# Kernel optimization log

Hardware: AMD Instinct MI355X
Metric: run time of the kernel (lower is better)

Reference implementation:

```python
import jax, jax.numpy as jnp
from jax import lax
import numpy as np

D_MODEL = 1024
BATCH = 8
SEQ = 4096
DEPTH = 1

MEM_LEN = 256
D_MIX = D_MODEL
DSA_HEADS = 8
DSA_HEAD_DIM = 64
IDX_HEADS = 8
IDX_DIM = 32
TOPK_MAX = 256
Q_BLOCK = 128
GLA_HEADS = 4
GLA_DK = 64
GLA_DV = 128
GLA_GATE_RANK = 16
GLA_GATE_TEMP = 16.0
GLA_CHUNK = 64
ROPE_THETA = 500000.0
ROPE_FRACTION = 4
XATTN_HEADS = 4
XATTN_HEAD_DIM = D_MODEL // XATTN_HEADS
PEER_N_KEYS = 128
PEER_N_EXPERTS = PEER_N_KEYS * PEER_N_KEYS
PEER_HEADS = 8
PEER_D_KEY = 256
PEER_TOPK = 16
PEER_BLOCK = 128
LN_EPS = 1e-5
RMS_EPS = 1e-6
DEEPNORM_ALPHA = (2.0 * DEPTH) ** 0.25
DEEPNORM_BETA = (8.0 * DEPTH) ** -0.25
IN_SPLITS = (
    DSA_HEADS * DSA_HEAD_DIM,
    DSA_HEADS * DSA_HEAD_DIM,
    DSA_HEADS * DSA_HEAD_DIM,
    IDX_HEADS * IDX_DIM,
    IDX_DIM,
    IDX_HEADS,
    GLA_HEADS * GLA_DK,
    GLA_HEADS * GLA_DK,
    GLA_HEADS * GLA_DV,
    GLA_GATE_RANK,
    GLA_HEADS * GLA_DV,
)
IN_IS_VALUE = (False, False, True, False, False, False, False, False, True, False, False)
IN_WIDTH = sum(IN_SPLITS)


def layer_norm(x, g, b):
    xf = x.astype(jnp.float32)
    mu = jnp.mean(xf, axis=-1, keepdims=True)
    var = jnp.mean(jnp.square(xf - mu), axis=-1, keepdims=True)
    return ((xf - mu) * lax.rsqrt(var + LN_EPS) * g.astype(jnp.float32) + b.astype(jnp.float32)).astype(x.dtype)


def rms_norm(x, g):
    xf = x.astype(jnp.float32)
    return xf * lax.rsqrt(jnp.mean(jnp.square(xf), axis=-1, keepdims=True) + RMS_EPS) * g.astype(jnp.float32)


def rotary_partial(x, positions):
    d = x.shape[-1]
    r = d // ROPE_FRACTION
    half = r // 2
    inv_freq = ROPE_THETA ** (-jnp.arange(half, dtype=jnp.float32) / half)
    ang = positions.astype(jnp.float32)[..., None] * inv_freq
    cos = jnp.cos(ang)[:, :, None, :]
    sin = jnp.sin(ang)[:, :, None, :]
    xf = x.astype(jnp.float32)
    x1, x2, x_pass = xf[..., :half], xf[..., half:r], xf[..., r:]
    out = jnp.concatenate([x1 * cos - x2 * sin, x2 * cos + x1 * sin, x_pass], axis=-1)
    return out.astype(x.dtype)


def dsa_attention(q, k, v, q_idx, k_idx, w_idx):
    B, S = q.shape[0], q.shape[1]
    n_sel = min(TOPK_MAX, S // 4)
    nb = S // Q_BLOCK

    def to_blocks(a):
        return jnp.moveaxis(a.reshape((B, nb, Q_BLOCK) + a.shape[2:]), 1, 0)

    k_idx_f = k_idx.astype(jnp.float32)
    key_pos = jnp.arange(S)
    b_ix = jnp.arange(B)[:, None, None]
    idx_scale = IDX_DIM ** -0.5
    w_scale = IDX_HEADS ** -0.5
    attn_scale = DSA_HEAD_DIM ** -0.5

    def block(args):
        blk, qb, qib, wb = args
        q_pos = blk * Q_BLOCK + jnp.arange(Q_BLOCK)
        causal = key_pos[None, :] <= q_pos[:, None]
        dots = jnp.einsum('bqhd,bsd->bqhs', qib.astype(jnp.float32), k_idx_f) * idx_scale
        score = jnp.einsum('bqh,bqhs->bqs', wb.astype(jnp.float32) * w_scale, jax.nn.relu(dots))
        score = jnp.where(causal[None], score, -jnp.inf)
        _, sel = lax.top_k(score, n_sel)
        valid = sel <= q_pos[None, :, None]
        k_sel = k[b_ix, sel]
        v_sel = v[b_ix, sel]
        logits = jnp.einsum('bqhd,bqkhd->bqhk', qb.astype(jnp.float32), k_sel.astype(jnp.float32)) * attn_scale
        logits = jnp.where(valid[:, :, None, :], logits, -jnp.inf)
        p = jax.nn.softmax(logits, axis=-1)
        return jnp.einsum('bqhk,bqkhd->bqhd', p.astype(v.dtype), v_sel)

    outs = lax.map(block, (jnp.arange(nb), to_blocks(q), to_blocks(q_idx), to_blocks(w_idx)))
    return jnp.moveaxis(outs, 0, 1).reshape(B, S, DSA_HEADS * DSA_HEAD_DIM)


def gla_chunked(q, k, v, log_a):
    B, S, H, dk = q.shape
    dv = v.shape[-1]
    C = GLA_CHUNK
    N = S // C

    def chunks(a):
        return a.astype(jnp.float32).reshape(B, N, C, H, a.shape[-1]).transpose(0, 3, 1, 2, 4)

    qc = chunks(q) * dk ** -0.5
    kc, vc, ac = chunks(k), chunks(v), chunks(log_a)
    bcum = jnp.cumsum(ac, axis=3)
    b_last = bcum[:, :, :, -1:, :]
    q_dec = qc * jnp.exp(bcum)
    k_inv = kc * jnp.exp(-bcum)
    k_to_end = kc * jnp.exp(b_last - bcum)
    causal = jnp.tril(jnp.ones((C, C), dtype=bool))
    attn = jnp.where(causal, jnp.einsum('bhncd,bhnsd->bhncs', q_dec, k_inv), 0.0)
    o_intra = jnp.einsum('bhncs,bhnse->bhnce', attn, vc)
    chunk_kv = jnp.einsum('bhnsd,bhnse->bhnde', k_to_end, vc)
    chunk_decay = jnp.exp(b_last[:, :, :, 0, :])

    def step(state, inp):
        decay, kv = inp
        return decay[..., None] * state + kv, state

    init = jnp.zeros((B, H, dk, dv), jnp.float32)
    _, prev = lax.scan(step, init, (jnp.moveaxis(chunk_decay, 2, 0), jnp.moveaxis(chunk_kv, 2, 0)))
    prev = jnp.moveaxis(prev, 0, 2)
    o_inter = jnp.einsum('bhncd,bhnde->bhnce', q_dec, prev)
    return (o_intra + o_inter).transpose(0, 2, 3, 1, 4).reshape(B, S, H, dv)


def hybrid_mixer(x, positions, w_in, gate_up, gate_bias, norm_g, w_out):
    B, S, _ = x.shape
    proj = jnp.einsum('bsd,de->bse', x, w_in)
    splits = np.cumsum(IN_SPLITS)[:-1].tolist()
    (q, k, v, q_idx, k_idx, w_idx, g_q, g_k, g_v, g_lr, g_r) = jnp.split(proj, splits, axis=-1)

    def heads(a, n):
        return a.reshape(B, S, n, a.shape[-1] // n)

    q = rotary_partial(heads(q, DSA_HEADS), positions)
    k = rotary_partial(heads(k, DSA_HEADS), positions)
    q_idx = rotary_partial(heads(q_idx, IDX_HEADS), positions)
    k_idx = rotary_partial(k_idx[:, :, None, :], positions)[:, :, 0, :]
    y_dsa = dsa_attention(q, k, heads(v, DSA_HEADS), q_idx, k_idx, w_idx)

    log_a = jax.nn.log_sigmoid((g_lr @ gate_up + gate_bias).astype(jnp.float32)) / GLA_GATE_TEMP
    o = gla_chunked(heads(g_q, GLA_HEADS), heads(g_k, GLA_HEADS), heads(g_v, GLA_HEADS),
                    log_a.reshape(B, S, GLA_HEADS, GLA_DK))
    o = rms_norm(o, norm_g).reshape(B, S, GLA_HEADS * GLA_DV).astype(x.dtype)
    y_gla = o * jax.nn.silu(g_r)

    y = jnp.concatenate([y_dsa, y_gla], axis=-1)
    return y @ w_out


def memory_cross_attention(x, mem, w_q, w_k, w_v, w_o):
    B, S, _ = x.shape
    M = mem.shape[1]
    q = (x @ w_q).reshape(B, S, XATTN_HEADS, XATTN_HEAD_DIM)
    k = (mem @ w_k).reshape(B, M, XATTN_HEADS, XATTN_HEAD_DIM)
    v = (mem @ w_v).reshape(B, M, XATTN_HEADS, XATTN_HEAD_DIM)
    logits = jnp.einsum('bshd,bmhd->bhsm', q.astype(jnp.float32), k.astype(jnp.float32)) * XATTN_HEAD_DIM ** -0.5
    p = jax.nn.softmax(logits, axis=-1).astype(v.dtype)
    o = jnp.einsum('bhsm,bmhd->bshd', p, v).reshape(B, S, D_MODEL)
    return o @ w_o


def peer(x, w_query, sub_keys_1, sub_keys_2, expert_down, expert_up):
    B, S, D = x.shape
    half = PEER_D_KEY // 2
    q = (x @ w_query).reshape(B, S, PEER_HEADS, PEER_D_KEY).astype(jnp.float32)
    s1 = jnp.einsum('bshd,nd->bshn', q[..., :half], sub_keys_1.astype(jnp.float32))
    s2 = jnp.einsum('bshd,nd->bshn', q[..., half:], sub_keys_2.astype(jnp.float32))
    v1, i1 = lax.top_k(s1, PEER_TOPK)
    v2, i2 = lax.top_k(s2, PEER_TOPK)
    n_cand = PEER_TOPK * PEER_TOPK
    cand = (v1[..., :, None] + v2[..., None, :]).reshape(B, S, PEER_HEADS, n_cand)
    cand_idx = (i1[..., :, None] * PEER_N_KEYS + i2[..., None, :]).reshape(B, S, PEER_HEADS, n_cand)
    top_s, pos = lax.top_k(cand, PEER_TOPK)
    experts = jnp.take_along_axis(cand_idx, pos, axis=-1)
    gates = jax.nn.softmax(top_s, axis=-1)

    T = B * S
    nb = T // PEER_BLOCK
    hk = PEER_HEADS * PEER_TOPK
    xb = x.reshape(nb, PEER_BLOCK, D)
    eb = experts.reshape(nb, PEER_BLOCK, hk)
    gb = gates.reshape(nb, PEER_BLOCK, hk)

    def block(args):
        xt, et, gt = args
        u = expert_down[et]
        act = jax.nn.gelu(jnp.einsum('td,tkd->tk', xt, u).astype(jnp.float32), approximate=False)
        vv = expert_up[et]
        return jnp.einsum('tk,tkd->td', (gt * act).astype(xt.dtype), vv)

    y = lax.map(block, (xb, eb, gb))
    return y.reshape(B, S, D)


def setup_inputs(seed: int = 0) -> dict:
    key = jax.random.key(seed)
    ks = jax.random.split(key, 24)
    f32 = jnp.float32
    nrm = lambda k, shape, scale: jax.random.normal(k, shape, f32) * scale
    col_scale = jnp.concatenate([jnp.full((n,), DEEPNORM_BETA if is_v else 1.0, f32)
                                 for n, is_v in zip(IN_SPLITS, IN_IS_VALUE)])
    return {
        "x": nrm(ks[0], (BATCH, SEQ, D_MODEL), 1.0),
        "positions": jnp.broadcast_to(jnp.arange(SEQ, dtype=jnp.int32)[None, :], (BATCH, SEQ)),
        "mem": nrm(ks[1], (BATCH, MEM_LEN, D_MODEL), 1.0),
        "w_in": nrm(ks[2], (DEPTH, D_MODEL, IN_WIDTH), D_MODEL ** -0.5) * col_scale,
        "gla_gate_up": nrm(ks[3], (DEPTH, GLA_GATE_RANK, GLA_HEADS * GLA_DK), GLA_GATE_RANK ** -0.5),
        "gla_gate_bias": nrm(ks[4], (DEPTH, GLA_HEADS * GLA_DK), 0.1),
        "gla_norm_g": 1.0 + nrm(ks[5], (DEPTH, GLA_DV), 0.01),
        "w_out": nrm(ks[6], (DEPTH, D_MIX, D_MODEL), D_MIX ** -0.5) * DEEPNORM_BETA,
        "ln_mix_g": 1.0 + nrm(ks[7], (DEPTH, D_MODEL), 0.01),
        "ln_mix_b": nrm(ks[8], (DEPTH, D_MODEL), 0.01),
        "xattn_w_q": nrm(ks[9], (DEPTH, D_MODEL, D_MODEL), D_MODEL ** -0.5),
        "xattn_w_k": nrm(ks[10], (DEPTH, D_MODEL, D_MODEL), D_MODEL ** -0.5),
        "xattn_w_v": nrm(ks[11], (DEPTH, D_MODEL, D_MODEL), D_MODEL ** -0.5) * DEEPNORM_BETA,
        "xattn_w_o": nrm(ks[12], (DEPTH, D_MODEL, D_MODEL), D_MODEL ** -0.5) * DEEPNORM_BETA,
        "ln_mem_g": 1.0 + nrm(ks[13], (DEPTH, D_MODEL), 0.01),
        "ln_mem_b": nrm(ks[14], (DEPTH, D_MODEL), 0.01),
        "peer_w_query": nrm(ks[15], (DEPTH, D_MODEL, PEER_HEADS * PEER_D_KEY), D_MODEL ** -0.5),
        "peer_sub_keys_1": nrm(ks[16], (DEPTH, PEER_N_KEYS, PEER_D_KEY // 2), (PEER_D_KEY // 2) ** -0.5),
        "peer_sub_keys_2": nrm(ks[17], (DEPTH, PEER_N_KEYS, PEER_D_KEY // 2), (PEER_D_KEY // 2) ** -0.5),
        "peer_expert_down": nrm(ks[18], (DEPTH, PEER_N_EXPERTS, D_MODEL), D_MODEL ** -0.5),
        "peer_expert_up": nrm(ks[19], (DEPTH, PEER_N_EXPERTS, D_MODEL), PEER_HEADS ** -0.5) * DEEPNORM_BETA,
        "ln_ffn_g": 1.0 + nrm(ks[20], (DEPTH, D_MODEL), 0.01),
        "ln_ffn_b": nrm(ks[21], (DEPTH, D_MODEL), 0.01),
    }


def reference(x, positions, mem, w_in, gla_gate_up, gla_gate_bias, gla_norm_g, w_out,
              ln_mix_g, ln_mix_b, xattn_w_q, xattn_w_k, xattn_w_v, xattn_w_o, ln_mem_g, ln_mem_b,
              peer_w_query, peer_sub_keys_1, peer_sub_keys_2, peer_expert_down, peer_expert_up,
              ln_ffn_g, ln_ffn_b):
# ... rest of the reference not shown
```

## Files before the change

### kernel.hip

```cpp
#include <hip/hip_runtime.h>
#include <hip/hip_cooperative_groups.h>
#include <cstdio>
#include <cmath>
namespace cg = cooperative_groups;

#define DI __device__ __forceinline__
typedef short bf16x8 __attribute__((ext_vector_type(8)));
typedef short bf16x4 __attribute__((ext_vector_type(4)));
typedef float f32x16 __attribute__((ext_vector_type(16)));
typedef float f32x4 __attribute__((ext_vector_type(4)));
typedef unsigned u32x4 __attribute__((ext_vector_type(4)));
typedef unsigned u32x2 __attribute__((ext_vector_type(2)));
typedef unsigned short u16;
typedef __bf16 bf2_t __attribute__((ext_vector_type(2)));
typedef float f2_t __attribute__((ext_vector_type(2)));

#define MFMA(a, b, c) __builtin_amdgcn_mfma_f32_32x32x16_bf16((a), (b), (c), 0, 0, 0)

constexpr int T_ = 32768;
constexpr int S_ = 4096;
constexpr int TMW = 2368;
constexpr int TM_Q = 0, TM_K = 512, TM_QI = 1024, TM_KI = 1280, TM_WI = 1312, TM_GLR = 1320, TM_GQ = 1344, TM_GK = 1600, TM_GR = 1856;
constexpr int PROJ_N = 3456;
constexpr float ALPHA = 1.189207115002721f;
constexpr size_t MiB = 1024 * 1024;

constexpr size_t OFF_XB = 0;
constexpr size_t OFF_EXD = 64 * MiB;
constexpr size_t OFF_EXU = 96 * MiB;
constexpr size_t OFF_WIN = 128 * MiB;
constexpr size_t OFF_WOUT = OFF_WIN + (size_t)PROJ_N * 1024 * 2;
constexpr size_t OFF_WQ = OFF_WOUT + 2 * MiB;
constexpr size_t OFF_WK = OFF_WQ + 2 * MiB;
constexpr size_t OFF_WV = OFF_WK + 2 * MiB;
constexpr size_t OFF_WO = OFF_WV + 2 * MiB;
constexpr size_t OFF_WPQ = OFF_WO + 2 * MiB;
constexpr size_t OFF_MEMB = 152 * MiB;
constexpr size_t OFF_MEMK = 156 * MiB;
constexpr size_t OFF_MEMVT = 160 * MiB;
constexpr size_t OFF_THR = 164 * MiB;
constexpr size_t OFF_SK = OFF_THR + 256 * 1024;
constexpr size_t OFF_DECAY = OFF_SK + 128 * 1024;
constexpr size_t OFF_ESC = 165 * MiB;
constexpr size_t OFF_TM = 168 * MiB;
constexpr size_t OFF_VT = 316 * MiB;
constexpr size_t OFF_KFR = 476 * MiB;
constexpr size_t OFF_GVT = 348 * MiB;
constexpr size_t OFF_KVT = 380 * MiB;
constexpr size_t OFF_PREV = 444 * MiB;
constexpr size_t OFF_H = 168 * MiB;
constexpr size_t OFF_HB = 296 * MiB;
constexpr size_t OFF_QX = 360 * MiB;
constexpr size_t OFF_OX = 424 * MiB;
constexpr size_t OFF_EIDX = 0;
constexpr size_t OFF_GATE = 16 * MiB;

struct Params {
  const float* x; const int* positions; const float* mem; const float* w_in;
  const float* gate_up; const float* gate_bias; const float* norm_g; const float* w_out;
  const float* ln_mix_g; const float* ln_mix_b;
  const float* wq; const float* wk; const float* wv; const float* wo;
  const float* ln_mem_g; const float* ln_mem_b;
  const float* w_pq; const float* sk1; const float* sk2; const float* ex_down; const float* ex_up;
  const float* ln_ffn_g; const float* ln_ffn_b;
  float* out; char* ws;
};

DI unsigned pk_bf16(float a, float b) {
  f2_t v = {a, b};
  bf2_t r = __builtin_convertvector(v, bf2_t);
  return __builtin_bit_cast(unsigned, r);
}
DI u16 f2bf(float a) { return (u16)(pk_bf16(a, 0.f) & 0xffffu); }
DI float bf2f(u16 u) { return __uint_as_float(((unsigned)u) << 16); }
DI float bflo(unsigned u) { return __uint_as_float(u << 16); }
DI float bfhi(unsigned u) { return __uint_as_float(u & 0xffff0000u); }
DI int crow(int i, int h) { return (i & 3) + 8 * (i >> 2) + 4 * h; }
DI bf16x8 ldg8(const u16* p) { return *reinterpret_cast<const bf16x8*>(p); }
DI bf16x8 pack8(float a0, float a1, float a2, float a3, float a4, float a5, float a6, float a7) {
  u32x4 r; r[0] = pk_bf16(a0, a1); r[1] = pk_bf16(a2, a3); r[2] = pk_bf16(a4, a5); r[3] = pk_bf16(a6, a7);
  return __builtin_bit_cast(bf16x8, r);
}
DI bf16x8 cat44(bf16x4 lo, bf16x4 hi) { return __builtin_shufflevector(lo, hi, 0, 1, 2, 3, 4, 5, 6, 7); }
DI void st4bf(u16* p, float a, float b, float c, float d) {
  u32x2 v; v[0] = pk_bf16(a, b); v[1] = pk_bf16(c, d);
  *reinterpret_cast<u32x2*>(p) = v;
}
DI float wave_sum(float v) {
// ... 329 lines not shown
#pragma unroll
  for (int d = 1; d < 64; d <<= 1) {
    int t = __shfl_up(v, d);
    if (lane >= d) v += t;
  }
  return v;
}

DI void dsa_thr_item(const Params& p, int b, int qblk, char* smem) {
  unsigned* hist = (unsigned*)smem;
  unsigned* pref = (unsigned*)(smem + 32768);
  int* rank = (int*)(smem + 32768 + 128);
  const u16* tm = (const u16*)(p.ws + OFF_TM);
  const int tid = threadIdx.x, lane = tid & 63, wave = tid >> 6, lr = lane & 31, lh = lane >> 5;
  const int q0 = qblk * 32;
  u16* qi = (u16*)(smem + 33280);
  for (int i = tid; i < 32 * 32; i += 512) {
    int q = i >> 5, ch = i & 31;
    *reinterpret_cast<u32x4*>(qi + q * 264 + ch * 8) = *reinterpret_cast<const u32x4*>(tm + (size_t)(b * S_ + q0 + q) * TMW + TM_QI + ch * 8);
  }
  float wq[8];
  {
    bf16x8 w8 = ldg8(tm + (size_t)(b * S_ + q0 + lr) * TMW + TM_WI);
#pragma unroll
    for (int hd = 0; hd < 8; ++hd) wq[hd] = bf2f((u16)w8[hd]) * 0.0625f;
  }
  const u16* qil = qi + lr * 264 + lh * 8;
  if (tid < 32) { pref[tid] = 0u; rank[tid] = min(256, q0 + tid + 1); }
  for (int pass = 0; pass < 4; ++pass) {
    for (int i = tid; i < 8192; i += 512) hist[i] = 0u;
    __syncthreads();
    const int shift = 24 - 8 * pass;
    const unsigned mypref = pref[lr];
    for (int kt = wave; kt <= qblk; kt += 8) {
      const u16* krow = tm + (size_t)(b * S_ + kt * 32 + lr) * TMW + TM_KI + lh * 8;
      bf16x8 k0 = ldg8(krow), k1 = ldg8(krow + 16);
      float sc[16];
#pragma unroll
      for (int i = 0; i < 16; ++i) sc[i] = 0.f;
#pragma unroll
      for (int hd = 0; hd < 8; ++hd) {
        f32x16 a = zero16();
        a = MFMA(k0, *reinterpret_cast<const bf16x8*>(qil + hd * 32), a);
        a = MFMA(k1, *reinterpret_cast<const bf16x8*>(qil + hd * 32 + 16), a);
#pragma unroll
        for (int i = 0; i < 16; ++i) sc[i] = fmaf(wq[hd], fmaxf(a[i], 0.f), sc[i]);
      }
#pragma unroll
      for (int i = 0; i < 16; ++i) {
        int kp = kt * 32 + crow(i, lh);
        unsigned ky = fkey(sc[i]);
        unsigned hi = (ky >> shift);
        if (kp <= q0 + lr && (hi >> 8) == mypref) atomicAdd(&hist[(hi & 255u) * 32 + lr], 1u);
      }
    }
    __syncthreads();
#pragma unroll 1
    for (int qq = 0; qq < 4; ++qq) {
      const int q = wave * 4 + qq;
      const int rk = rank[q];
      int c[4];
#pragma unroll
      for (int j = 0; j < 4; ++j) c[j] = (int)hist[(255 - 4 * lane - j) * 32 + q];
      int s = c[0] + c[1] + c[2] + c[3];
      int P = wave_incl_scan(s, lane);
      int excl = P - s;
      if (P >= rk && excl < rk) {
        int cum = excl; int bin = 0; int nr = 1; bool found = false;
#pragma unroll
// ... 158 lines not shown
  for (int j = 0; j < 16; ++j) gu[j] = p.gate_up[j * 256 + h * 64 + d];
  const float bias = p.gate_bias[h * 64 + d];
  __syncthreads();
  float v[8]; float run = 0.f;
#pragma unroll
  for (int r = 0; r < 8; ++r) {
    const int c = cgp * 8 + r;
    float z = bias;
#pragma unroll
    for (int j = 0; j < 16; ++j) z = fmaf(glr_s[c * 16 + j], gu[j], z);
    float la = (fminf(z, 0.f) - log1pf(__expf(-fabsf(z)))) * 0.0625f;
    run += la; v[r] = run;
  }
  segtot[cgp * 64 + d] = run;
  __syncthreads();
  float off = 0.f;
#pragma unroll
  for (int g = 0; g < 8; ++g) off += (g < cgp) ? segtot[g * 64 + d] : 0.f;
#pragma unroll
  for (int r = 0; r < 8; ++r) bc[(cgp * 8 + r) * 64 + d] = off + v[r];
  __syncthreads();
}

DI void gla_g1_item(const Params& p, int item, char* smem) {
  float* bc = (float*)smem;
  float* glr_s = (float*)(smem + 16384);
  float* segtot = (float*)(smem + 20480);
  u16* KeT = (u16*)(smem + 22528);
  const int b = item >> 8, h = (item >> 6) & 3, n = item & 63;
  const u16* tm = (const u16*)(p.ws + OFF_TM);
  const u16* gvT = (const u16*)(p.ws + OFF_GVT);
  const int tid = threadIdx.x, lane = tid & 63, wave = tid >> 6, lr = lane & 31, lh = lane >> 5;
  const int tok0 = b * S_ + n * 64;
  gla_bcum(p, b, h, n, bc, glr_s, segtot);
  {
    const int d = tid & 63, cgp = tid >> 6;
    const float blast = bc[63 * 64 + d];
    float f[8];
#pragma unroll
    for (int r = 0; r < 8; ++r) {
      const int c = cgp * 8 + r;
      float kv = bf2f(tm[(size_t)(tok0 + c) * TMW + TM_GK + h * 64 + d]);
      f[r] = kv * __expf(blast - bc[c * 64 + d]);
    }
    *reinterpret_cast<bf16x8*>(KeT + d * 72 + cgp * 8) = pack8(f[0], f[1], f[2], f[3], f[4], f[5], f[6], f[7]);
    if (cgp == 0) ((float*)(p.ws + OFF_DECAY))[item * 64 + d] = __expf(blast);
  }
  __syncthreads();
  {
    const int et = wave & 3, dtl = wave >> 2;
    f32x16 acc = zero16();
    const u16* arow = gvT + ((size_t)b * 512 + h * 128 + et * 32 + lr) * 4096 + n * 64 + lh * 8;
#pragma unroll
    for (int ks = 0; ks < 4; ++ks) {
      bf16x8 a = ldg8(arow + ks * 16);
      bf16x8 bb = *reinterpret_cast<const bf16x8*>(KeT + (dtl * 32 + lr) * 72 + ks * 16 + lh * 8);
      acc = MFMA(a, bb, acc);
    }
    float* kvT = (float*)(p.ws + OFF_KVT);
#pragma unroll
    for (int i = 0; i < 16; ++i) kvT[((size_t)item * 128 + et * 32 + crow(i, lh)) * 64 + dtl * 32 + lr] = acc[i];
  }
  __syncthreads();
}

DI void gla_scan(const Params& p) {
  const float* kvT = (const float*)(p.ws + OFF_KVT);
  const float* decay = (const float*)(p.ws + OFF_DECAY);
  u16* prev = (u16*)(p.ws + OFF_PREV);
  const int gtid = blockIdx.x * blockDim.x + threadIdx.x;
  const int gn = gridDim.x * blockDim.x;
  for (int u = gtid; u < 32 * 2048; u += gn) {
    const int bh = u >> 11, rem = u & 2047, e = rem >> 4, d4 = (rem & 15) * 4;
    f32x4 st = {0.f, 0.f, 0.f, 0.f};
#pragma unroll 4
    for (int n = 0; n < 64; ++n) {
      const int item = bh * 64 + n;
      st4bf(prev + ((size_t)item * 128 + e) * 64 + d4, st[0], st[1], st[2], st[3]);
      f32x4 dc = *reinterpret_cast<const f32x4*>(decay + item * 64 + d4);
      f32x4 kv = *reinterpret_cast<const f32x4*>(kvT + ((size_t)item * 128 + e) * 64 + d4);
      st = dc * st + kv;
    }
  }
}

DI void gla_g3_item(const Params& p, int item, char* smem) {
  float* bc = (float*)smem;
  float* glr_s = (float*)(smem + 16384);
  float* segtot = (float*)(smem + 20480);
  float* red = (float*)(smem + 22528);
  const int b = item >> 8, h = (item >> 6) & 3, n = item & 63;
  const u16* tm = (const u16*)(p.ws + OFF_TM);
  const u16* gvT = (const u16*)(p.ws + OFF_GVT);
  const u16* prev = (const u16*)(p.ws + OFF_PREV);
  const int tid = threadIdx.x, lane = tid & 63, wave = tid >> 6, lr = lane & 31, lh = lane >> 5;
  const int tok0 = b * S_ + n * 64;
  gla_bcum(p, b, h, n, bc, glr_s, segtot);
  const int et = wave & 3, ct = wave >> 2;
  bf16x8 Qd[4];
  {
    const int c = ct * 32 + lr;
#pragma unroll
    for (int ks = 0; ks < 4; ++ks) {
      bf16x8 raw = ldg8(tm + (size_t)(tok0 + c) * TMW + TM_GQ + h * 64 + ks * 16 + lh * 8);
      float f[8];
#pragma unroll
      for (int j = 0; j < 8; ++j) f[j] = bf2f((u16)raw[j]) * 0.125f * __expf(bc[c * 64 + ks * 16 + lh * 8 + j]);
      Qd[ks] = pack8(f[0], f[1], f[2], f[3], f[4], f[5], f[6], f[7]);
    }
  }
  f32x16 O = zero16();
  const u16* vrow = gvT + ((size_t)b * 512 + h * 128 + et * 32 + lr) * 4096 + n * 64 + 4 * lh;
#pragma unroll
  for (int st = 0; st < 2; ++st) {
    if (st <= ct) {
      f32x16 A = zero16();
      const int s = st * 32 + lr;
#pragma unroll
      for (int ks = 0; ks < 4; ++ks) {
        bf16x8 raw = ldg8(tm + (size_t)(tok0 + s) * TMW + TM_GK + h * 64 + ks * 16 + lh * 8);
        float f[8];
#pragma unroll
        for (int j = 0; j < 8; ++j) f[j] = bf2f((u16)raw[j]) * __expf(-bc[s * 64 + ks * 16 + lh * 8 + j]);
        bf16x8 Ki = pack8(f[0], f[1], f[2], f[3], f[4], f[5], f[6], f[7]);
        A = MFMA(Ki, Qd[ks], A);
      }
      float pv[16];
#pragma unroll
      for (int i = 0; i < 16; ++i) pv[i] = (st * 32 + crow(i, lh) <= ct * 32 + lr) ? A[i] : 0.f;
#pragma unroll
      for (int s2 = 0; s2 < 2; ++s2) {
        bf16x8 Pf = pack8(pv[8 * s2], pv[8 * s2 + 1], pv[8 * s2 + 2], pv[8 * s2 + 3], pv[8 * s2 + 4], pv[8 * s2 + 5], pv[8 * s2 + 6], pv[8 * s2 + 7]);
        const u16* vp = vrow + st * 32 + 16 * s2;
        bf16x4 lo = *reinterpret_cast<const bf16x4*>(vp);
        bf16x4 hi = *reinterpret_cast<const bf16x4*>(vp + 8);
        O = MFMA(cat44(lo, hi), Pf, O);
      }
    }
  }
  {
    const u16* srow = prev + ((size_t)item * 128 + et * 32 + lr) * 64 + lh * 8;
#pragma unroll
    for (int ks = 0; ks < 4; ++ks) O = MFMA(ldg8(srow + ks * 16), Qd[ks], O);
  }
  float ss = 0.f;
#pragma unroll
  for (int i = 0; i < 16; ++i) ss += O[i] * O[i];
  ss += __shfl_xor(ss, 32);
  if (lh == 0) red[(ct * 4 + et) * 32 + lr] = ss;
  __syncthreads();
  const float tot = red[(ct * 4 + 0) * 32 + lr] + red[(ct * 4 + 1) * 32 + lr] + red[(ct * 4 + 2) * 32 + lr] + red[(ct * 4 + 3) * 32 + lr];
  const float rinv = rsqrtf(tot * (1.f / 128.f) + 1e-6f);
  const int tok = tok0 + ct * 32 + lr;
  u16* y = (u16*)(p.ws + OFF_XB);
#pragma unroll
  for (int g = 0; g < 4; ++g) {
    const int e0 = et * 32 + 8 * g + 4 * lh;
    u32x2 gr = *reinterpret_cast<const u32x2*>(tm + (size_t)tok * TMW + TM_GR + h * 128 + e0);
    f32x4 ng = *reinterpret_cast<const f32x4*>(p.norm_g + e0);
    float grv[4] = {bflo(gr[0]), bfhi(gr[0]), bflo(gr[1]), bfhi(gr[1])};
    float o[4];
#pragma unroll
    for (int r = 0; r < 4; ++r) {
      float sl = grv[r] / (1.f + __expf(-grv[r]));
      o[r] = O[4 * g + r] * rinv * ng[r] * sl;
    }
    st4bf(y + (size_t)tok * 1024 + 512 + h * 128 + e0, o[0], o[1], o[2], o[3]);
  }
  __syncthreads();
}

template <int MODE>
DI void phase_gemm(const Params& p, const u16* X, const u16* Wt, int N, const float* resid, float* outf, u16* outb, int ldo, char* smem) {
  const int ntn = N / 128;
  const int total = 128 * ntn;
  const int tid = threadIdx.x, lane = tid & 63, wave = tid >> 6;
  const int fw = wave & 1, tq = wave >> 1, lr = lane & 31, lh = lane >> 5;
// ... 168 lines not shown
    const float b0 = bv[0];
#pragma unroll
    for (int i = 0; i < 16; ++i) { cur[i] = av[i] + b0; pp[i] = 0; }
    float sel[16]; int eid[16];
#pragma unroll
    for (int r = 0; r < 16; ++r) {
      float best = cur[0]; int bi = 0; int bj = pp[0];
#pragma unroll
      for (int i = 1; i < 16; ++i) if (cur[i] > best) { best = cur[i]; bi = i; bj = pp[i]; }
      sel[r] = best;
      eid[r] = (int)ai[bi] * 128 + (int)bi_[bj];
      const int nj = bj + 1;
      const float nv = (nj < 16) ? (av[bi] + bv[nj & 15]) : -INFINITY;
#pragma unroll
      for (int i = 0; i < 16; ++i) { cur[i] = (i == bi) ? nv : cur[i]; pp[i] = (i == bi) ? nj : pp[i]; }
    }
    float sum = 0.f;
    const float smax = sel[0];
#pragma unroll
    for (int r = 0; r < 16; ++r) { sel[r] = __expf(sel[r] - smax); sum += sel[r]; }
    const float inv = 1.f / sum;
    int* eo = (int*)(p.ws + OFF_EIDX) + (size_t)(tok0 + tid) * 128 + head * 16;
    float* go = (float*)(p.ws + OFF_GATE) + (size_t)(tok0 + tid) * 128 + head * 16;
#pragma unroll
    for (int r = 0; r < 16; ++r) { eo[r] = eid[r]; go[r] = sel[r] * inv; }
  }
  __syncthreads();
}

DI float dot2bf(unsigned a, unsigned b, float c) {
  return __builtin_amdgcn_fdot2_f32_bf16(__builtin_bit_cast(bf2_t, a), __builtin_bit_cast(bf2_t, b), c, false);
}

DI void phase_peer_ffn(const Params& p) {
  const char* exd = p.ws + OFF_EXD;
  const char* exu = p.ws + OFF_EXU;
  const float* esc = (const float*)(p.ws + OFF_ESC);
  const float* h = (const float*)(p.ws + OFF_H);
  const int* eidx = (const int*)(p.ws + OFF_EIDX);
  const float* gate = (const float*)(p.ws + OFF_GATE);
  const int lane = threadIdx.x & 63;
  const int gw = (blockIdx.x * blockDim.x + threadIdx.x) >> 6;
  const int nw = (gridDim.x * blockDim.x) >> 6;
  for (int tok = gw; tok < T_; tok += nw) {
    const float* xr = h + (size_t)tok * 1024 + lane * 16;
    float x[16];
#pragma unroll
    for (int c = 0; c < 4; ++c) {
      f32x4 t = *reinterpret_cast<const f32x4*>(xr + c * 4);
      x[4 * c] = t[0]; x[4 * c + 1] = t[1]; x[4 * c + 2] = t[2]; x[4 * c + 3] = t[3];
    }
    float yacc[16];
#pragma unroll
    for (int i = 0; i < 16; ++i) yacc[i] = 0.f;
    const int e_lo = eidx[(size_t)tok * 128 + lane];
    const int e_hi = eidx[(size_t)tok * 128 + 64 + lane];
    const float g_lo = gate[(size_t)tok * 128 + lane];
    const float g_hi = gate[(size_t)tok * 128 + 64 + lane];
#pragma unroll 1
    for (int eb = 0; eb < 16; ++eb) {
      const int ev = (eb < 8) ? e_lo : e_hi;
      const float gv = (eb < 8) ? g_lo : g_hi;
      const int lbase = (eb & 7) * 8;
      int er[8];
#pragma unroll
      for (int k = 0; k < 8; ++k) er[k] = __builtin_amdgcn_readlane(ev, lbase + k);
      u32x4 dr[8], ur[8];
#pragma unroll
      for (int k = 0; k < 8; ++k) dr[k] = *reinterpret_cast<const u32x4*>(exd + (size_t)er[k] * 1024 + lane * 16);
#pragma unroll
      for (int k = 0; k < 8; ++k) ur[k] = *reinterpret_cast<const u32x4*>(exu + (size_t)er[k] * 1024 + lane * 16);
      const int emine = __shfl(ev, lbase + (lane & 7));
      const float gsel = __shfl(gv, lbase + (lane & 7));
      const float sd = esc[emine];
      const float su = esc[16384 + emine];
      float part[8];
#pragma unroll
      for (int k = 0; k < 8; ++k) {
        float a0 = 0.f, a1 = 0.f;
#pragma unroll
        for (int w = 0; w < 4; ++w) {
          f2_t lo = __builtin_amdgcn_cvt_pk_f32_fp8((int)dr[k][w], false);
          f2_t hi = __builtin_amdgcn_cvt_pk_f32_fp8((int)dr[k][w], true);
          a0 = fmaf(lo[0], x[4 * w], a0); a1 = fmaf(lo[1], x[4 * w + 1], a1);
          a0 = fmaf(hi[0], x[4 * w + 2], a0); a1 = fmaf(hi[1], x[4 * w + 3], a1);
        }
        part[k] = a0 + a1;
      }
      float r4[4], r2[2], r1;
#pragma unroll
      for (int k = 0; k < 4; ++k) {
        float send = (lane & 1) ? part[2 * k] : part[2 * k + 1];
        float keep = (lane & 1) ? part[2 * k + 1] : part[2 * k];
        r4[k] = keep + __shfl_xor(send, 1);
      }
#pragma unroll
      for (int k = 0; k < 2; ++k) {
        float send = (lane & 2) ? r4[2 * k] : r4[2 * k + 1];
        float keep = (lane & 2) ? r4[2 * k + 1] : r4[2 * k];
        r2[k] = keep + __shfl_xor(send, 2);
      }
      {
        float send = (lane & 4) ? r2[0] : r2[1];
        float keep = (lane & 4) ? r2[1] : r2[0];
        r1 = keep + __shfl_xor(send, 4);
      }
      r1 += __shfl_xor(r1, 8);
      r1 += __shfl_xor(r1, 16);
      r1 += __shfl_xor(r1, 32);
      r1 *= sd;
      const float act = 0.5f * r1 * (1.f + erff(r1 * 0.70710678118654752f));
      const float coef = gsel * act * su;
#pragma unroll
      for (int k = 0; k < 8; ++k) {
        const float ck = __int_as_float(__builtin_amdgcn_readlane(__float_as_int(coef), k));
#pragma unroll
        for (int w = 0; w < 4; ++w) {
          f2_t lo = __builtin_amdgcn_cvt_pk_f32_fp8((int)ur[k][w], false);
          f2_t hi = __builtin_amdgcn_cvt_pk_f32_fp8((int)ur[k][w], true);
          yacc[4 * w] = fmaf(ck, lo[0], yacc[4 * w]);
          yacc[4 * w + 1] = fmaf(ck, lo[1], yacc[4 * w + 1]);
          yacc[4 * w + 2] = fmaf(ck, hi[0], yacc[4 * w + 2]);
          yacc[4 * w + 3] = fmaf(ck, hi[1], yacc[4 * w + 3]);
        }
      }
    }
    float v[16];
#pragma unroll
    for (int i = 0; i < 16; ++i) v[i] = ALPHA * x[i] + yacc[i];
    float s = 0.f;
#pragma unroll
    for (int i = 0; i < 16; ++i) s += v[i];
    const float mean = wave_sum(s) * (1.f / 1024.f);
    float q = 0.f;
#pragma unroll
    for (int i = 0; i < 16; ++i) { float d = v[i] - mean; q += d * d; }
    const float rstd = rsqrtf(wave_sum(q) * (1.f / 1024.f) + 1e-5f);
    float* orow = p.out + (size_t)tok * 1024 + lane * 16;
#pragma unroll
    for (int c = 0; c < 4; ++c) {
      f32x4 gg = *reinterpret_cast<const f32x4*>(p.ln_ffn_g + lane * 16 + c * 4);
      f32x4 bb = *reinterpret_cast<const f32x4*>(p.ln_ffn_b + lane * 16 + c * 4);
      f32x4 o;
#pragma unroll
      for (int k = 0; k < 4; ++k) o[k] = (v[4 * c + k] - mean) * rstd * gg[k] + bb[k];
      *reinterpret_cast<f32x4*>(orow + c * 4) = o;
    }
  }
}

constexpr size_t OFF_BAR = 166 * MiB;
DI void gbar(unsigned* ctr, unsigned target) {
  asm volatile("s_waitcnt vmcnt(0)" ::: "memory");
  __syncthreads();
  if (threadIdx.x == 0) {
    __builtin_amdgcn_fence(__ATOMIC_RELEASE, "agent");
    asm volatile("s_waitcnt vmcnt(0)" ::: "memory");
    __hip_atomic_fetch_add(ctr, 1u, __ATOMIC_RELAXED, __HIP_MEMORY_SCOPE_AGENT);
    while (__hip_atomic_load(ctr, __ATOMIC_RELAXED, __HIP_MEMORY_SCOPE_AGENT) < target) __builtin_amdgcn_s_sleep(2);
    __builtin_amdgcn_fence(__ATOMIC_ACQUIRE, "agent");
    asm volatile("s_waitcnt vmcnt(0)" ::: "memory");
  }
// ... 20 lines not shown
  }
  for (int it = blockIdx.x; it < 2048; it += G) gla_g1_item(p, it, smem);
  gbar(bar, (unsigned)(2 * G));

  for (int k = 0; k * G < 1024; ++k) {
    int j = (k & 1) ? (G - 1 - (int)blockIdx.x) : (int)blockIdx.x;
    int idx = k * G + j;
    if (idx < 1024) dsa_attn_item(p, idx & 7, 127 - (idx >> 3), smem);
  }
  gla_scan(p);
  gbar(bar, (unsigned)(3 * G));

  for (int it = blockIdx.x; it < 2048; it += G) gla_g3_item(p, it, smem);
  gbar(bar, (unsigned)(4 * G));

  phase_gemm<0>(p, (const u16*)(ws + OFF_XB), (const u16*)(ws + OFF_WOUT), 1024, p.x, (float*)(ws + OFF_H), nullptr, 0, smem);
  gbar(bar, (unsigned)(5 * G));
  phase_ln(p, (float*)(ws + OFF_H), (u16*)(ws + OFF_HB), p.ln_mix_g, p.ln_mix_b);
  gbar(bar, (unsigned)(6 * G));

  phase_gemm<2>(p, (const u16*)(ws + OFF_HB), (const u16*)(ws + OFF_WQ), 1024, nullptr, nullptr, (u16*)(ws + OFF_QX), 1024, smem);
  gbar(bar, (unsigned)(7 * G));
  phase_xattn(p);
  gbar(bar, (unsigned)(8 * G));
  phase_gemm<0>(p, (const u16*)(ws + OFF_OX), (const u16*)(ws + OFF_WO), 1024, (const float*)(ws + OFF_H), (float*)(ws + OFF_H), nullptr, 0, smem);
  gbar(bar, (unsigned)(9 * G));
  phase_ln(p, (float*)(ws + OFF_H), (u16*)(ws + OFF_HB), p.ln_mem_g, p.ln_mem_b);
  gbar(bar, (unsigned)(10 * G));

  phase_gemm<1>(p, (const u16*)(ws + OFF_HB), (const u16*)(ws + OFF_WPQ), 2048, nullptr, nullptr, (u16*)(ws + OFF_QX), 2048, smem);
  gbar(bar, (unsigned)(11 * G));
  for (int it = blockIdx.x; it < 2048; it += G) peer_topk_item(p, it >> 3, it & 7, smem);
  gbar(bar, (unsigned)(12 * G));
  phase_peer_ffn(p);
}

extern "C" void kernel_launch(void* const* d_in, const int* in_sizes, int n_in,
                              void* d_out, int out_size, void* d_ws, size_t ws_size,
                              hipStream_t stream) {
  static int grid_blocks = 0;
  if (!grid_blocks) {
    int dev = 0, cus = 0, per_cu = 0;
    (void)hipGetDevice(&dev);
    (void)hipDeviceGetAttribute(&cus, hipDeviceAttributeMultiprocessorCount, dev);
    (void)hipOccupancyMaxActiveBlocksPerMultiprocessor(&per_cu, fwd_megakernel, 512, 0);
    if (per_cu > 1) per_cu = 1;
    grid_blocks = cus * per_cu;
    if (grid_blocks > 256) grid_blocks = 256;
    if (ws_size < 512 * MiB) fprintf(stderr, "workspace too small: %zu\n", ws_size);
  }
  Params p{};
  p.x = (const float*)d_in[0]; p.positions = (const int*)d_in[1]; p.mem = (const float*)d_in[2]; p.w_in = (const float*)d_in[3];
  p.gate_up = (const float*)d_in[4]; p.gate_bias = (const float*)d_in[5]; p.norm_g = (const float*)d_in[6]; p.w_out = (const float*)d_in[7];
  p.ln_mix_g = (const float*)d_in[8]; p.ln_mix_b = (const float*)d_in[9];
  p.wq = (const float*)d_in[10]; p.wk = (const float*)d_in[11]; p.wv = (const float*)d_in[12]; p.wo = (const float*)d_in[13];
  p.ln_mem_g = (const float*)d_in[14]; p.ln_mem_b = (const float*)d_in[15];
  p.w_pq = (const float*)d_in[16]; p.sk1 = (const float*)d_in[17]; p.sk2 = (const float*)d_in[18];
  p.ex_down = (const float*)d_in[19]; p.ex_up = (const float*)d_in[20];
  p.ln_ffn_g = (const float*)d_in[21]; p.ln_ffn_b = (const float*)d_in[22];
  p.out = (float*)d_out; p.ws = (char*)d_ws;
  (void)hipMemsetAsync((char*)d_ws + OFF_BAR, 0, 256, stream);
  void* args[] = {&p};
  hipError_t e = hipLaunchCooperativeKernel((void*)fwd_megakernel, dim3(grid_blocks), dim3(512), args, 0, stream);
  if (e != hipSuccess) fprintf(stderr, "cooperative launch failed: %s (grid %d)\n", hipGetErrorString(e), grid_blocks);
}
```

Measured before the change: 3.848 ms.

## Split PEER into expert-sliced down phase and up phase; prefetch loads in GLA and indexer

The PEER FFN is split into two phases. The first is a down-projection pass that processes experts in two index slices, so each pass's slice of the down table stays cache-resident; it writes per-expert coefficients to workspace. The second is an up pass that gathers 16 experts per batch. The GLA chunk kernels now save the cumulative decay to global memory, which removes the recomputed bcum in g3, and they hoist their global loads ahead of compute. The indexer top-k loop software-prefetches the next key tile. This adds a grid barrier, extra workspace traffic and register pressure.

```diff
diff --git a/kernel.hip b/kernel.hip
--- a/kernel.hip
+++ b/kernel.hip
@@ -27,7 +27,8 @@
 
 constexpr size_t OFF_XB = 0;
 constexpr size_t OFF_EXD = 64 * MiB;
-constexpr size_t OFF_EXU = 96 * MiB;
+constexpr size_t OFF_EXU = 80 * MiB;
+constexpr size_t OFF_BCG = 96 * MiB;
 constexpr size_t OFF_WIN = 128 * MiB;
 constexpr size_t OFF_WOUT = OFF_WIN + (size_t)PROJ_N * 1024 * 2;
 constexpr size_t OFF_WQ = OFF_WOUT + 2 * MiB;
@@ -54,6 +55,7 @@
 constexpr size_t OFF_OX = 424 * MiB;
 constexpr size_t OFF_EIDX = 0;
 constexpr size_t OFF_GATE = 16 * MiB;
+constexpr size_t OFF_COEF = 32 * MiB;
 
 struct Params {
   const float* x; const int* positions; const float* mem; const float* w_in;
@@ -449,9 +451,18 @@
     __syncthreads();
     const int shift = 24 - 8 * pass;
     const unsigned mypref = pref[lr];
+    const u16* kib = tm + (size_t)(b * S_ + lr) * TMW + TM_KI + lh * 8;
+    bf16x8 kn0, kn1;
+    {
+      const int kt0 = min(wave, qblk);
+      kn0 = ldg8(kib + (size_t)(kt0 * 32) * TMW); kn1 = ldg8(kib + (size_t)(kt0 * 32) * TMW + 16);
+    }
     for (int kt = wave; kt <= qblk; kt += 8) {
-      const u16* krow = tm + (size_t)(b * S_ + kt * 32 + lr) * TMW + TM_KI + lh * 8;
-      bf16x8 k0 = ldg8(krow), k1 = ldg8(krow + 16);
+      const bf16x8 k0 = kn0, k1 = kn1;
+      {
+        const int ktn = min(kt + 8, qblk);
+        kn0 = ldg8(kib + (size_t)(ktn * 32) * TMW); kn1 = ldg8(kib + (size_t)(ktn * 32) * TMW + 16);
+      }
       float sc[16];
 #pragma unroll
       for (int i = 0; i < 16; ++i) sc[i] = 0.f;
@@ -676,15 +687,33 @@
   const u16* gvT = (const u16*)(p.ws + OFF_GVT);
   const int tid = threadIdx.x, lane = tid & 63, wave = tid >> 6, lr = lane & 31, lh = lane >> 5;
   const int tok0 = b * S_ + n * 64;
+  u16 kraw[8];
+  {
+    const int d = tid & 63, cgp = tid >> 6;
+#pragma unroll
+    for (int r = 0; r < 8; ++r) kraw[r] = tm[(size_t)(tok0 + cgp * 8 + r) * TMW + TM_GK + h * 64 + d];
+  }
+  bf16x8 afr[4];
+  {
+    const int et = wave & 3;
+    const u16* arow = gvT + ((size_t)b * 512 + h * 128 + et * 32 + lr) * 4096 + n * 64 + lh * 8;
+#pragma unroll
+    for (int ks = 0; ks < 4; ++ks) afr[ks] = ldg8(arow + ks * 16);
+  }
   gla_bcum(p, b, h, n, bc, glr_s, segtot);
   {
     const int d = tid & 63, cgp = tid >> 6;
     const float blast = bc[63 * 64 + d];
+    {
+      float* bcg = (float*)(p.ws + OFF_BCG) + (size_t)item * 4096;
+#pragma unroll
+      for (int r = 0; r < 8; ++r) bcg[(cgp * 8 + r) * 64 + d] = bc[(cgp * 8 + r) * 64 + d];
+    }
     float f[8];
 #pragma unroll
     for (int r = 0; r < 8; ++r) {
       const int c = cgp * 8 + r;
-      float kv = bf2f(tm[(size_t)(tok0 + c) * TMW + TM_GK + h * 64 + d]);
+      float kv = bf2f(kraw[r]);
       f[r] = kv * __expf(blast - bc[c * 64 + d]);
     }
     *reinterpret_cast<bf16x8*>(KeT + d * 72 + cgp * 8) = pack8(f[0], f[1], f[2], f[3], f[4], f[5], f[6], f[7]);
@@ -694,10 +723,9 @@
   {
     const int et = wave & 3, dtl = wave >> 2;
     f32x16 acc = zero16();
-    const u16* arow = gvT + ((size_t)b * 512 + h * 128 + et * 32 + lr) * 4096 + n * 64 + lh * 8;
 #pragma unroll
     for (int ks = 0; ks < 4; ++ks) {
-      bf16x8 a = ldg8(arow + ks * 16);
+      bf16x8 a = afr[ks];
       bf16x8 bb = *reinterpret_cast<const bf16x8*>(KeT + (dtl * 32 + lr) * 72 + ks * 16 + lh * 8);
       acc = MFMA(a, bb, acc);
     }
@@ -729,32 +757,48 @@
 }
 
 DI void gla_g3_item(const Params& p, int item, char* smem) {
-  float* bc = (float*)smem;
-  float* glr_s = (float*)(smem + 16384);
-  float* segtot = (float*)(smem + 20480);
-  float* red = (float*)(smem + 22528);
+  float* red = (float*)smem;
   const int b = item >> 8, h = (item >> 6) & 3, n = item & 63;
   const u16* tm = (const u16*)(p.ws + OFF_TM);
   const u16* gvT = (const u16*)(p.ws + OFF_GVT);
   const u16* prev = (const u16*)(p.ws + OFF_PREV);
+  const float* bcg = (const float*)(p.ws + OFF_BCG) + (size_t)item * 4096;
   const int tid = threadIdx.x, lane = tid & 63, wave = tid >> 6, lr = lane & 31, lh = lane >> 5;
   const int tok0 = b * S_ + n * 64;
-  gla_bcum(p, b, h, n, bc, glr_s, segtot);
   const int et = wave & 3, ct = wave >> 2;
+  bf16x8 qraw[4], kraw[2][4], sfr[4];
+  bf16x4 vlo[2][2], vhi[2][2];
+  f32x4 bq[4][2];
+  {
+    const u16* vrow0 = gvT + ((size_t)b * 512 + h * 128 + et * 32 + lr) * 4096 + n * 64 + 4 * lh;
+    const u16* srow0 = prev + ((size_t)item * 128 + et * 32 + lr) * 64 + lh * 8;
+#pragma unroll
+    for (int ks = 0; ks < 4; ++ks) {
+      qraw[ks] = ldg8(tm + (size_t)(tok0 + ct * 32 + lr) * TMW + TM_GQ + h * 64 + ks * 16 + lh * 8);
+      kraw[0][ks] = ldg8(tm + (size_t)(tok0 + lr) * TMW + TM_GK + h * 64 + ks * 16 + lh * 8);
+      kraw[1][ks] = ldg8(tm + (size_t)(tok0 + ct * 32 + lr) * TMW + TM_GK + h * 64 + ks * 16 + lh * 8);
+      sfr[ks] = ldg8(srow0 + ks * 16);
+      bq[ks][0] = *reinterpret_cast<const f32x4*>(bcg + (ct * 32 + lr) * 64 + ks * 16 + lh * 8);
+      bq[ks][1] = *reinterpret_cast<const f32x4*>(bcg + (ct * 32 + lr) * 64 + ks * 16 + lh * 8 + 4);
+    }
+#pragma unroll
+    for (int st = 0; st < 2; ++st)
+#pragma unroll
+      for (int s2 = 0; s2 < 2; ++s2) {
+        const u16* vp = vrow0 + (st * ct) * 32 + 16 * s2;
+        vlo[st][s2] = *reinterpret_cast<const bf16x4*>(vp);
+        vhi[st][s2] = *reinterpret_cast<const bf16x4*>(vp + 8);
+      }
+  }
   bf16x8 Qd[4];
-  {
-    const int c = ct * 32 + lr;
-#pragma unroll
-    for (int ks = 0; ks < 4; ++ks) {
-      bf16x8 raw = ldg8(tm + (size_t)(tok0 + c) * TMW + TM_GQ + h * 64 + ks * 16 + lh * 8);
-      float f[8];
-#pragma unroll
-      for (int j = 0; j < 8; ++j) f[j] = bf2f((u16)raw[j]) * 0.125f * __expf(bc[c * 64 + ks * 16 + lh * 8 + j]);
-      Qd[ks] = pack8(f[0], f[1], f[2], f[3], f[4], f[5], f[6], f[7]);
-    }
+#pragma unroll
+  for (int ks = 0; ks < 4; ++ks) {
+    float f[8];
+#pragma unroll
+    for (int j = 0; j < 8; ++j) f[j] = bf2f((u16)qraw[ks][j]) * 0.125f * __expf(bq[ks][j >> 2][j & 3]);
+    Qd[ks] = pack8(f[0], f[1], f[2], f[3], f[4], f[5], f[6], f[7]);
   }
   f32x16 O = zero16();
-  const u16* vrow = gvT + ((size_t)b * 512 + h * 128 + et * 32 + lr) * 4096 + n * 64 + 4 * lh;
 #pragma unroll
   for (int st = 0; st < 2; ++st) {
     if (st <= ct) {
@@ -762,10 +806,11 @@
       const int s = st * 32 + lr;
 #pragma unroll
       for (int ks = 0; ks < 4; ++ks) {
-        bf16x8 raw = ldg8(tm + (size_t)(tok0 + s) * TMW + TM_GK + h * 64 + ks * 16 + lh * 8);
+        f32x4 b0 = (st == 1) ? bq[ks][0] : *reinterpret_cast<const f32x4*>(bcg + s * 64 + ks * 16 + lh * 8);
+        f32x4 b1 = (st == 1) ? bq[ks][1] : *reinterpret_cast<const f32x4*>(bcg + s * 64 + ks * 16 + lh * 8 + 4);
         float f[8];
 #pragma unroll
-        for (int j = 0; j < 8; ++j) f[j] = bf2f((u16)raw[j]) * __expf(-bc[s * 64 + ks * 16 + lh * 8 + j]);
+        for (int j = 0; j < 8; ++j) f[j] = bf2f((u16)kraw[st][ks][j]) * __expf(-((j < 4) ? b0[j & 3] : b1[j & 3]));
         bf16x8 Ki = pack8(f[0], f[1], f[2], f[3], f[4], f[5], f[6], f[7]);
         A = MFMA(Ki, Qd[ks], A);
       }
@@ -775,18 +820,12 @@
 #pragma unroll
       for (int s2 = 0; s2 < 2; ++s2) {
         bf16x8 Pf = pack8(pv[8 * s2], pv[8 * s2 + 1], pv[8 * s2 + 2], pv[8 * s2 + 3], pv[8 * s2 + 4], pv[8 * s2 + 5], pv[8 * s2 + 6], pv[8 * s2 + 7]);
-        const u16* vp = vrow + st * 32 + 16 * s2;
-        bf16x4 lo = *reinterpret_cast<const bf16x4*>(vp);
-        bf16x4 hi = *reinterpret_cast<const bf16x4*>(vp + 8);
-        O = MFMA(cat44(lo, hi), Pf, O);
-      }
-    }
-  }
-  {
-    const u16* srow = prev + ((size_t)item * 128 + et * 32 + lr) * 64 + lh * 8;
-#pragma unroll
-    for (int ks = 0; ks < 4; ++ks) O = MFMA(ldg8(srow + ks * 16), Qd[ks], O);
-  }
+        O = MFMA(cat44(vlo[st][s2], vhi[st][s2]), Pf, O);
+      }
+    }
+  }
+#pragma unroll
+  for (int ks = 0; ks < 4; ++ks) O = MFMA(sfr[ks], Qd[ks], O);
   float ss = 0.f;
 #pragma unroll
   for (int i = 0; i < 16; ++i) ss += O[i] * O[i];
@@ -1021,88 +1060,131 @@
   return __builtin_amdgcn_fdot2_f32_bf16(__builtin_bit_cast(bf2_t, a), __builtin_bit_cast(bf2_t, b), c, false);
 }
 
+DI float reduce8(float (&part)[8], int lane) {
+  float r4[4], r2[2], r1;
+#pragma unroll
+  for (int k = 0; k < 4; ++k) {
+    float send = (lane & 1) ? part[2 * k] : part[2 * k + 1];
+    float keep = (lane & 1) ? part[2 * k + 1] : part[2 * k];
+    r4[k] = keep + __shfl_xor(send, 1);
+  }
+#pragma unroll
+  for (int k = 0; k < 2; ++k) {
+    float send = (lane & 2) ? r4[2 * k] : r4[2 * k + 1];
+    float keep = (lane & 2) ? r4[2 * k + 1] : r4[2 * k];
+    r2[k] = keep + __shfl_xor(send, 2);
+  }
+  {
+    float send = (lane & 4) ? r2[0] : r2[1];
+    float keep = (lane & 4) ? r2[1] : r2[0];
+    r1 = keep + __shfl_xor(send, 4);
+  }
+  r1 += __shfl_xor(r1, 8);
+  r1 += __shfl_xor(r1, 16);
+  r1 += __shfl_xor(r1, 32);
+  return r1;
+}
+
+DI void phase_peer_down(const Params& p) {
+  const char* exd = p.ws + OFF_EXD;
+  const float* esc = (const float*)(p.ws + OFF_ESC);
+  const u16* hb = (const u16*)(p.ws + OFF_HB);
+  const int* eidx = (const int*)(p.ws + OFF_EIDX);
+  const float* gate = (const float*)(p.ws + OFF_GATE);
+  float* coefw = (float*)(p.ws + OFF_COEF);
+  const int lane = threadIdx.x & 63;
+  const int gw = (blockIdx.x * blockDim.x + threadIdx.x) >> 6;
+  const int nw = (gridDim.x * blockDim.x) >> 6;
+#pragma unroll 1
+  for (int sl = 0; sl < 2; ++sl) {
+#pragma unroll 1
+    for (int tok = gw; tok < T_; tok += nw) {
+      float x[16];
+      {
+        const u16* xr = hb + (size_t)tok * 1024 + lane * 16;
+        u32x4 a = *reinterpret_cast<const u32x4*>(xr);
+        u32x4 c = *reinterpret_cast<const u32x4*>(xr + 8);
+#pragma unroll
+        for (int w = 0; w < 4; ++w) { x[2 * w] = bflo(a[w]); x[2 * w + 1] = bfhi(a[w]); x[8 + 2 * w] = bflo(c[w]); x[8 + 2 * w + 1] = bfhi(c[w]); }
+      }
+#pragma unroll 1
+      for (int half = 0; half < 2; ++half) {
+        const int ev = eidx[(size_t)tok * 128 + half * 64 + lane];
+        const float gv = gate[(size_t)tok * 128 + half * 64 + lane];
+        unsigned long long m = __builtin_amdgcn_ballot_w64((ev >> 13) == sl);
+        while (m != 0ull) {
+          int pos[8];
+          const int first = __builtin_ctzll(m);
+#pragma unroll
+          for (int k = 0; k < 8; ++k) {
+            if (m != 0ull) { pos[k] = __builtin_ctzll(m); m &= m - 1ull; } else pos[k] = -1;
+          }
+          u32x4 dr[8];
+#pragma unroll
+          for (int k = 0; k < 8; ++k) {
+            const int er = __builtin_amdgcn_readlane(ev, pos[k] >= 0 ? pos[k] : first);
+            dr[k] = *reinterpret_cast<const u32x4*>(exd + (size_t)er * 1024 + lane * 16);
+          }
+          int pmine = pos[0];
+#pragma unroll
+          for (int k = 1; k < 8; ++k) pmine = ((lane & 7) == k) ? pos[k] : pmine;
+          const int psafe = pmine >= 0 ? pmine : first;
+          const int emine = __shfl(ev, psafe);
+          const float gsel = __shfl(gv, psafe);
+          const float sd = esc[emine];
+          const float su = esc[16384 + emine];
+          float part[8];
+#pragma unroll
+          for (int k = 0; k < 8; ++k) {
+            float a0 = 0.f, a1 = 0.f;
+#pragma unroll
+            for (int w = 0; w < 4; ++w) {
+              f2_t lo = __builtin_amdgcn_cvt_pk_f32_fp8((int)dr[k][w], false);
+              f2_t hi = __builtin_amdgcn_cvt_pk_f32_fp8((int)dr[k][w], true);
+              a0 = fmaf(lo[0], x[4 * w], a0); a1 = fmaf(lo[1], x[4 * w + 1], a1);
+              a0 = fmaf(hi[0], x[4 * w + 2], a0); a1 = fmaf(hi[1], x[4 * w + 3], a1);
+            }
+            part[k] = a0 + a1;
+          }
+          float r1 = reduce8(part, lane) * sd;
+          const float act = 0.5f * r1 * (1.f + erff(r1 * 0.70710678118654752f));
+          if (lane < 8 && pmine >= 0) coefw[(size_t)tok * 128 + half * 64 + pmine] = gsel * act * su;
+        }
+      }
+    }
+  }
+}
+
 DI void phase_peer_ffn(const Params& p) {
-  const char* exd = p.ws + OFF_EXD;
   const char* exu = p.ws + OFF_EXU;
-  const float* esc = (const float*)(p.ws + OFF_ESC);
   const float* h = (const float*)(p.ws + OFF_H);
   const int* eidx = (const int*)(p.ws + OFF_EIDX);
-  const float* gate = (const float*)(p.ws + OFF_GATE);
+  const float* coefw = (const float*)(p.ws + OFF_COEF);
   const int lane = threadIdx.x & 63;
   const int gw = (blockIdx.x * blockDim.x + threadIdx.x) >> 6;
   const int nw = (gridDim.x * blockDim.x) >> 6;
   for (int tok = gw; tok < T_; tok += nw) {
-    const float* xr = h + (size_t)tok * 1024 + lane * 16;
-    float x[16];
-#pragma unroll
-    for (int c = 0; c < 4; ++c) {
-      f32x4 t = *reinterpret_cast<const f32x4*>(xr + c * 4);
-      x[4 * c] = t[0]; x[4 * c + 1] = t[1]; x[4 * c + 2] = t[2]; x[4 * c + 3] = t[3];
-    }
     float yacc[16];
 #pragma unroll
     for (int i = 0; i < 16; ++i) yacc[i] = 0.f;
     const int e_lo = eidx[(size_t)tok * 128 + lane];
     const int e_hi = eidx[(size_t)tok * 128 + 64 + lane];
-    const float g_lo = gate[(size_t)tok * 128 + lane];
-    const float g_hi = gate[(size_t)tok * 128 + 64 + lane];
+    const float c_lo = coefw[(size_t)tok * 128 + lane];
+    const float c_hi = coefw[(size_t)tok * 128 + 64 + lane];
 #pragma unroll 1
-    for (int eb = 0; eb < 16; ++eb) {
-      const int ev = (eb < 8) ? e_lo : e_hi;
-      const float gv = (eb < 8) ? g_lo : g_hi;
-      const int lbase = (eb & 7) * 8;
-      int er[8];
-#pragma unroll
-      for (int k = 0; k < 8; ++k) er[k] = __builtin_amdgcn_readlane(ev, lbase + k);
-      u32x4 dr[8], ur[8];
-#pragma unroll
-      for (int k = 0; k < 8; ++k) dr[k] = *reinterpret_cast<const u32x4*>(exd + (size_t)er[k] * 1024 + lane * 16);
-#pragma unroll
-      for (int k = 0; k < 8; ++k) ur[k] = *reinterpret_cast<const u32x4*>(exu + (size_t)er[k] * 1024 + lane * 16);
-      const int emine = __shfl(ev, lbase + (lane & 7));
-      const float gsel = __shfl(gv, lbase + (lane & 7));
-      const float sd = esc[emine];
-      const float su = esc[16384 + emine];
-      float part[8];
-#pragma unroll
-      for (int k = 0; k < 8; ++k) {
-        float a0 = 0.f, a1 = 0.f;
-#pragma unroll
-        for (int w = 0; w < 4; ++w) {
-          f2_t lo = __builtin_amdgcn_cvt_pk_f32_fp8((int)dr[k][w], false);
-          f2_t hi = __builtin_amdgcn_cvt_pk_f32_fp8((int)dr[k][w], true);
-          a0 = fmaf(lo[0], x[4 * w], a0); a1 = fmaf(lo[1], x[4 * w + 1], a1);
-          a0 = fmaf(hi[0], x[4 * w + 2], a0); a1 = fmaf(hi[1], x[4 * w + 3], a1);
-        }
-        part[k] = a0 + a1;
-      }
-      float r4[4], r2[2], r1;
-#pragma unroll
-      for (int k = 0; k < 4; ++k) {
-        float send = (lane & 1) ? part[2 * k] : part[2 * k + 1];
-        float keep = (lane & 1) ? part[2 * k + 1] : part[2 * k];
-        r4[k] = keep + __shfl_xor(send, 1);
-      }
-#pragma unroll
-      for (int k = 0; k < 2; ++k) {
-        float send = (lane & 2) ? r4[2 * k] : r4[2 * k + 1];
-        float keep = (lane & 2) ? r4[2 * k + 1] : r4[2 * k];
-        r2[k] = keep + __shfl_xor(send, 2);
-      }
-      {
-        float send = (lane & 4) ? r2[0] : r2[1];
-        float keep = (lane & 4) ? r2[1] : r2[0];
-        r1 = keep + __shfl_xor(send, 4);
-      }
-      r1 += __shfl_xor(r1, 8);
-      r1 += __shfl_xor(r1, 16);
-      r1 += __shfl_xor(r1, 32);
-      r1 *= sd;
-      const float act = 0.5f * r1 * (1.f + erff(r1 * 0.70710678118654752f));
-      const float coef = gsel * act * su;
-#pragma unroll
-      for (int k = 0; k < 8; ++k) {
-        const float ck = __int_as_float(__builtin_amdgcn_readlane(__float_as_int(coef), k));
+    for (int eb = 0; eb < 8; ++eb) {
+      const int ev = (eb < 4) ? e_lo : e_hi;
+      const float cv = (eb < 4) ? c_lo : c_hi;
+      const int lbase = (eb & 3) * 16;
+      u32x4 ur[16];
+#pragma unroll
+      for (int k = 0; k < 16; ++k) {
+        const int er = __builtin_amdgcn_readlane(ev, lbase + k);
+        ur[k] = *reinterpret_cast<const u32x4*>(exu + (size_t)er * 1024 + lane * 16);
+      }
+#pragma unroll
+      for (int k = 0; k < 16; ++k) {
+        const float ck = __int_as_float(__builtin_amdgcn_readlane(__float_as_int(cv), lbase + k));
 #pragma unroll
         for (int w = 0; w < 4; ++w) {
           f2_t lo = __builtin_amdgcn_cvt_pk_f32_fp8((int)ur[k][w], false);
@@ -1114,9 +1196,14 @@
         }
       }
     }
+    const float* xr = h + (size_t)tok * 1024 + lane * 16;
     float v[16];
 #pragma unroll
-    for (int i = 0; i < 16; ++i) v[i] = ALPHA * x[i] + yacc[i];
+    for (int c = 0; c < 4; ++c) {
+      f32x4 t = *reinterpret_cast<const f32x4*>(xr + c * 4);
+#pragma unroll
+      for (int k = 0; k < 4; ++k) v[4 * c + k] = ALPHA * t[k] + yacc[4 * c + k];
+    }
     float s = 0.f;
 #pragma unroll
     for (int i = 0; i < 16; ++i) s += v[i];
@@ -1203,6 +1290,8 @@
   gbar(bar, (unsigned)(11 * G));
   for (int it = blockIdx.x; it < 2048; it += G) peer_topk_item(p, it >> 3, it & 7, smem);
   gbar(bar, (unsigned)(12 * G));
+  phase_peer_down(p);
+  gbar(bar, (unsigned)(13 * G));
   phase_peer_ffn(p);
 }
 
```

Result: no change. 3.777 ms (-1.8%).
